# Kernel tuning notes

Hardware: AMD Instinct MI355X
Metric: run time of the kernel (lower is better)

## Reference

```python
"""Two layers of a bidirectional hybrid encoder trunk with parallel head groups.

Each layer: RMSNorm -> one combined input projection whose columns are split
among three token-mixer head groups that all read the same normalised input:
  A) bidirectional gated linear attention (GLA, chunked, low-rank per-key decay)
  B) bidirectional HGRN2 gated linear recurrence with state expansion and a
     learned per-layer forget-gate lower bound that grows with depth
  C) multi-head latent attention (low-rank q / kv latents, decoupled rotary key)
The three group outputs are concatenated over head groups and mapped by one
output projection, then a residual add; then RMSNorm -> SwiGLU FFN -> residual.
A final RMSNorm closes the trunk.

Inputs:  x (BATCH, SEQ, D_MODEL) float32, positions (BATCH, SEQ) int32, weights.
Output:  (BATCH, SEQ, D_MODEL).
"""
import jax, jax.numpy as jnp
from jax import lax
import numpy as np

D_MODEL = 2048
BATCH = 2
SEQ = 16384
DEPTH = 2

GLA_HEADS = 4
GLA_DK = 64
GLA_DV = 128
GLA_GATE_RANK = 16
GLA_GATE_TEMP = 16.0
HGRN_HEADS = 4
HGRN_DK = 128
HGRN_DV = 128
MLA_HEADS = 8
MLA_Q_RANK = 512
MLA_KV_RANK = 512
MLA_NOPE = 128
MLA_ROPE = 64
MLA_DV = 128
ROPE_THETA = 10000.0
GLA_WIDTH = GLA_HEADS * GLA_DV
HGRN_WIDTH = HGRN_HEADS * HGRN_DV
MLA_WIDTH = MLA_HEADS * MLA_DV
MIX_WIDTH = GLA_WIDTH + HGRN_WIDTH + MLA_WIDTH
IN_SPLITS = (
    GLA_HEADS * GLA_DK,
    GLA_HEADS * GLA_DK,
    GLA_WIDTH,
    GLA_GATE_RANK,
    GLA_GATE_RANK,
    GLA_WIDTH,
    HGRN_HEADS * HGRN_DK,
    HGRN_HEADS * HGRN_DK,
    HGRN_HEADS * HGRN_DK,
    HGRN_WIDTH,
    HGRN_WIDTH,
    MLA_Q_RANK,
    MLA_KV_RANK,
    MLA_ROPE,
)
D_IN = sum(IN_SPLITS)
D_FF = ((8 * D_MODEL // 3 + 255) // 256) * 256
CHUNK = 64
Q_BLOCK = 128
EPS = 1e-6


def rmsnorm(x, g):
    xf = x.astype(jnp.float32)
    y = xf * lax.rsqrt(jnp.mean(xf * xf, axis=-1, keepdims=True) + EPS) * g.astype(jnp.float32)
    return y.astype(x.dtype)


def to_heads(a, n_heads):
    b, t, _ = a.shape
    return a.reshape(b, t, n_heads, -1).transpose(0, 2, 1, 3).astype(jnp.float32)


def chunk_gated_scan(q, k, v, log_g):
    """S_t = diag(exp(log_g_t)) S_{t-1} + k_t^T v_t ; o_t = q_t S_t, chunkwise.
    q, k, log_g: (B, H, T, dk); v: (B, H, T, dv); float32."""
    b, h, t, dk = q.shape
    dv = v.shape[-1]
    n = t // CHUNK

    def to_chunks(a):
        return a.reshape(b, h, n, CHUNK, a.shape[-1]).transpose(2, 0, 1, 3, 4)

    qc, kc, vc = to_chunks(q), to_chunks(k), to_chunks(v)
    gc = jnp.cumsum(to_chunks(log_g), axis=3)
    mask = jnp.tril(jnp.ones((CHUNK, CHUNK), dtype=bool))

    def step(state, inp):
        q_, k_, v_, g_ = inp
        diff = g_[:, :, :, None, :] - g_[:, :, None, :, :]
        decay = jnp.exp(jnp.where(mask[:, :, None], diff, -jnp.inf))
        att = jnp.einsum('bhid,bhjd,bhijd->bhij', q_, k_, decay)
        o = (jnp.einsum('bhij,bhjv->bhiv', att, v_)
             + jnp.einsum('bhid,bhdv->bhiv', q_ * jnp.exp(g_), state))
        g_last = g_[:, :, -1:, :]
        k_dec = k_ * jnp.exp(g_last - g_)
        state = (state * jnp.exp(g_last[:, :, 0, :])[..., None]
                 + jnp.einsum('bhjd,bhjv->bhdv', k_dec, v_))
        return state, o

    s0 = jnp.zeros((b, h, dk, dv), jnp.float32)
    _, o = lax.scan(step, s0, (qc, kc, vc, gc))
    return o.transpose(1, 2, 0, 3, 4).reshape(b, h, t, dv)


def bidir_gated(q, k_f, k_b, v, lg_f, lg_b):
    def flip(a):
        return jnp.flip(a, axis=2)
    o_f = chunk_gated_scan(q, k_f, v, lg_f)
    o_b = flip(chunk_gated_scan(flip(q), flip(k_b), flip(v), flip(lg_b)))
    return o_f + o_b


def gated_out_norm(o, u_g, gain, n_heads):
    b, h, t, dv = o.shape
    o = o.transpose(0, 2, 1, 3)
    g = u_g.astype(jnp.float32).reshape(b, t, h, dv)
    return (rmsnorm(o, gain) * jax.nn.silu(g)).reshape(b, t, h * dv)


def gla_mixer(u_q, u_k, u_v, u_af, u_ab, u_g, gate_up, gate_bias, out_norm):
    q = to_heads(u_q, GLA_HEADS) * (GLA_DK ** -0.5)
    k = to_heads(u_k, GLA_HEADS)
    v = to_heads(u_v, GLA_HEADS)

    def log_decay(u_a, d):
        z = u_a.astype(jnp.float32) @ gate_up[d].astype(jnp.float32) + gate_bias[d].astype(jnp.float32)
        return to_heads(jax.nn.log_sigmoid(z) / GLA_GATE_TEMP, GLA_HEADS)

    o = bidir_gated(q, k, k, v, log_decay(u_af, 0), log_decay(u_ab, 1))
    return gated_out_norm(o, u_g, out_norm, GLA_HEADS).astype(u_q.dtype)


def hgrn2_mixer(u_q, u_ff, u_fb, u_i, u_g, lower_bound, out_norm):
    q = to_heads(jax.nn.silu(u_q.astype(jnp.float32)), HGRN_HEADS)
    v = to_heads(u_i, HGRN_HEADS)

    def gates(u_f, lb):
        z = to_heads(u_f, HGRN_HEADS)
        lb = lb.reshape(1, HGRN_HEADS, 1, HGRN_DK)
        key = (1.0 - lb) * jax.nn.sigmoid(-z)
        log_f = jnp.logaddexp(jnp.log(lb), jnp.log1p(-lb) + jax.nn.log_sigmoid(z))
        return key, log_f

    k_f, lf_f = gates(u_ff, lower_bound[0])
    k_b, lf_b = gates(u_fb, lower_bound[1])
    o = bidir_gated(q, k_f, k_b, v, lf_f, lf_b)
    return gated_out_norm(o, u_g, out_norm, HGRN_HEADS).astype(u_q.dtype)


def rope(x, cos, sin):
    x1, x2 = jnp.split(x, 2, axis=-1)
    return jnp.concatenate([x1 * cos - x2 * sin, x2 * cos + x1 * sin], axis=-1)


def mla_mixer(u_cq, u_ckv, u_kr, cos, sin, qa_norm, w_qb, kva_norm, w_kvb):
    b, t, _ = u_cq.shape
    dqk = MLA_NOPE + MLA_ROPE
    q = (rmsnorm(u_cq, qa_norm) @ w_qb).reshape(b, t, MLA_HEADS, dqk)
    q_rope = rope(q[..., MLA_NOPE:], cos[:, :, None, :], sin[:, :, None, :])
    q = jnp.concatenate([q[..., :MLA_NOPE], q_rope], axis=-1)
    kv = (rmsnorm(u_ckv, kva_norm) @ w_kvb).reshape(b, t, MLA_HEADS, MLA_NOPE + MLA_DV)
    k_rope = rope(u_kr, cos, sin)
    k = jnp.concatenate(
        [kv[..., :MLA_NOPE], jnp.broadcast_to(k_rope[:, :, None, :], (b, t, MLA_HEADS, MLA_ROPE))], axis=-1)
    kh = k.transpose(0, 2, 1, 3)
    vh = kv[..., MLA_NOPE:].transpose(0, 2, 1, 3)
    scale = dqk ** -0.5
    nb = t // Q_BLOCK
    qb = q.reshape(b, nb, Q_BLOCK, MLA_HEADS, dqk).transpose(1, 0, 3, 2, 4)

    def attend(qi):
        s = jnp.einsum('bhqd,bhkd->bhqk', qi, kh).astype(jnp.float32) * scale
        p = jax.nn.softmax(s, axis=-1).astype(vh.dtype)
        return jnp.einsum('bhqk,bhkd->bhqd', p, vh)

    o = lax.map(attend, qb)
    return o.transpose(1, 0, 3, 2, 4).reshape(b, t, MLA_WIDTH)


def swiglu(h, w1, w3, w2):
    return (jax.nn.silu(h @ w1) * (h @ w3)) @ w2


def setup_inputs(seed: int = 0) -> dict:
    key = jax.random.key(seed)
    ks = jax.random.split(key, 20)
    f32 = jnp.float32

    def nrm(k, shape, fan_in):
        return jax.random.normal(k, shape, f32) * (fan_in ** -0.5)

    def gain(k, shape):
        return 1.0 + 0.02 * jax.random.normal(k, shape, f32)

    x = jax.random.normal(ks[0], (BATCH, SEQ, D_MODEL), f32)
    offsets = jax.random.randint(ks[1], (BATCH, 1), 0, 4096)
    positions = (jnp.arange(SEQ, dtype=jnp.int32)[None, :] + offsets).astype(jnp.int32)
    return {
        "x": x,
        "positions": positions,
        "w_in": nrm(ks[2], (DEPTH, D_MODEL, D_IN), D_MODEL),
        "gla_gate_up": nrm(ks[3], (DEPTH, 2, GLA_GATE_RANK, GLA_HEADS * GLA_DK), GLA_GATE_RANK),
        "gla_gate_bias": 0.1 * jax.random.normal(ks[4], (DEPTH, 2, GLA_HEADS * GLA_DK), f32),
        "gla_out_norm": gain(ks[5], (DEPTH, GLA_DV)),
        "hgrn_lb_logits": 0.5 * jax.random.normal(ks[6], (2, DEPTH, HGRN_HEADS * HGRN_DK), f32),
        "hgrn_out_norm": gain(ks[7], (DEPTH, HGRN_DV)),
        "mla_qa_norm": gain(ks[8], (DEPTH, MLA_Q_RANK)),
        "mla_w_qb": nrm(ks[9], (DEPTH, MLA_Q_RANK, MLA_HEADS * (MLA_NOPE + MLA_ROPE)), MLA_Q_RANK),
        "mla_kva_norm": gain(ks[10], (DEPTH, MLA_KV_RANK)),
        "mla_w_kvb": nrm(ks[11], (DEPTH, MLA_KV_RANK, MLA_HEADS * (MLA_NOPE + MLA_DV)), MLA_KV_RANK),
        "w_out": nrm(ks[12], (DEPTH, MIX_WIDTH, D_MODEL), MIX_WIDTH),
        "norm_mix": gain(ks[13], (DEPTH, D_MODEL)),
        "norm_ffn": gain(ks[14], (DEPTH, D_MODEL)),
        "ffn_w1": nrm(ks[15], (DEPTH, D_MODEL, D_FF), D_MODEL),
        "ffn_w3": nrm(ks[16], (DEPTH, D_MODEL, D_FF), D_MODEL),
        "ffn_w2": nrm(ks[17], (DEPTH, D_FF, D_MODEL), D_FF),
        "norm_final": gain(ks[18], (D_MODEL,)),
    }


def reference(x, positions, w_in, gla_gate_up, gla_gate_bias, gla_out_norm, hgrn_lb_logits,
              hgrn_out_norm, mla_qa_norm, mla_w_qb, mla_kva_norm, mla_w_kvb, w_out,
              norm_mix, norm_ffn, ffn_w1, ffn_w3, ffn_w2, norm_final):
    inv_freq = 1.0 / (ROPE_THETA ** (jnp.arange(0, MLA_ROPE, 2, dtype=jnp.float32) / MLA_ROPE))
    ang = positions.astype(jnp.float32)[..., None] * inv_freq
    cos = jnp.cos(ang).astype(x.dtype)
    sin = jnp.sin(ang).astype(x.dtype)
    lb_cum = jnp.cumsum(jax.nn.softmax(hgrn_lb_logits.astype(jnp.float32), axis=1), axis=1)
    lower_bounds = lb_cum - lb_cum[:, :1]
    split_idx = np.cumsum(IN_SPLITS)[:-1].tolist()

    h = x
    for l in range(DEPTH):
        u = rmsnorm(h, norm_mix[l]) @ w_in[l]
        (gq, gk, gv, gaf, gab, gg, hq, hff, hfb, hi, hg, cq, ckv, kr) = jnp.split(u, split_idx, axis=-1)
        y_gla = gla_mixer(gq, gk, gv, gaf, gab, gg, gla_gate_up[l], gla_gate_bias[l], gla_out_norm[l])
        y_hgrn = hgrn2_mixer(hq, hff, hfb, hi, hg, lower_bounds[:, l], hgrn_out_norm[l])
        y_mla = mla_mixer(cq, ckv, kr, cos, sin, mla_qa_norm[l], mla_w_qb[l], mla_kva_norm[l], mla_w_kvb[l])
        mixed = jnp.concatenate([y_gla, y_hgrn, y_mla.astype(h.dtype)], axis=-1)
        h = h + mixed @ w_out[l]
        h = h + swiglu(rmsnorm(h, norm_ffn[l]), ffn_w1[l], ffn_w3[l], ffn_w2[l])
    return rmsnorm(h, norm_final)
```

## Files before the change

kernel.hip:

```cpp
#include <hip/hip_runtime.h>
#include <hip/hip_cooperative_groups.h>
#include <cstdint>
#include <cstdio>
namespace cg = cooperative_groups;
#ifndef PROBE_GEMM_REP
#define PROBE_GEMM_REP 1
#endif
#ifndef PROBE_SCAN_REP
#define PROBE_SCAN_REP 1
#endif
#ifndef PROBE_CVT_REP
#define PROBE_CVT_REP 1
#endif
#ifndef PROBE_ATT_REP
#define PROBE_ATT_REP 1
#endif
#ifndef PH_ATT
#define PH_ATT 1
#endif
#ifndef PH_S1
#define PH_S1 1
#endif
#ifndef PH_S2
#define PH_S2 1
#endif
#ifndef PH_S3
#define PH_S3 1
#endif
#ifndef PH_GEMM
#define PH_GEMM 63
#endif
#ifndef PH_MISC
#define PH_MISC 1
#endif

#define LAS __attribute__((address_space(3)))
typedef unsigned short bf16_t;
typedef short bf16x8 __attribute__((ext_vector_type(8)));
typedef short s16x4 __attribute__((ext_vector_type(4)));
typedef float f32x2 __attribute__((ext_vector_type(2)));
typedef float f32x4 __attribute__((ext_vector_type(4)));
typedef float f32x16 __attribute__((ext_vector_type(16)));
typedef unsigned u32x2 __attribute__((ext_vector_type(2)));
typedef unsigned u32x4 __attribute__((ext_vector_type(4)));

constexpr int NB = 2, T = 16384, M = NB * T, DM = 2048, DIN = 5216, DINP = 5376, DFF = 5632, DEPTH = 2;
constexpr int C_GQ = 0, C_GK = 256, C_GV = 512, C_GAF = 1024, C_GAB = 1040, C_GG = 1056, C_HQ = 1568, C_HFF = 2080, C_HFB = 2592, C_HI = 3104, C_HG = 3616,
              C_CQ = 4128, C_CKV = 4640, C_KR = 5152;
constexpr float EPS = 1e-6f;
constexpr int NCH = T / 64;
constexpr size_t MiB = 1048576;
constexpr size_t WS_WIN = 0, WS_WQB = 21 * MiB, WS_WKVB = WS_WQB + 3 * MiB / 2, WS_WOUT = WS_WKVB + 2 * MiB, WS_W13 = WS_WOUT + 8 * MiB, WS_W2 = WS_W13 + 44 * MiB;
constexpr size_t WS_XN = 99 * MiB, WS_U = 227 * MiB, WS_Q = 563 * MiB, WS_KN = 659 * MiB, WS_V = 723 * MiB, WS_KR = 787 * MiB, WS_SG = 791 * MiB, WS_SH = 855 * MiB,
                 WS_DG = 983 * MiB, WS_DH = 984 * MiB, WS_COS = 986 * MiB, WS_SIN = 990 * MiB, WS_LB = 994 * MiB, WS_BAR = 995 * MiB, WS_RSQ = WS_BAR + 16384, WS_END = 996 * MiB, WS_HB = WS_U, WS_HID = WS_U + 128 * MiB;
static_assert(WS_W2 + 22 * MiB <= WS_XN, "weights");
constexpr int LDS_BYTES = 131072 + 64;

struct KArgs { const void* in[19]; float* out; unsigned char* ws; };

__device__ __forceinline__ float bf2f(unsigned v) { return __uint_as_float(v << 16); }
__device__ __forceinline__ unsigned f2bf(float f) { unsigned u = __float_as_uint(f); return (u + 0x7fffu + ((u >> 16) & 1u)) >> 16; }
__device__ __forceinline__ unsigned pk2(float lo, float hi) { return f2bf(lo) | (f2bf(hi) << 16); }
typedef __bf16 bf16x2_t __attribute__((ext_vector_type(2)));
__device__ __forceinline__ unsigned cvt_pk_bf16(float lo, float hi) { f32x2 v = {lo, hi}; bf16x2_t b = __builtin_convertvector(v, bf16x2_t); return __builtin_bit_cast(unsigned, b); }
__device__ __forceinline__ float wave_sum(float v) {
#pragma unroll
    for (int o = 1; o < 64; o <<= 1) v += __shfl_xor(v, o);
    return v;
}
__device__ __forceinline__ unsigned char* opq(unsigned char* q) { asm volatile("" : "+s"(q)); return q; }
__device__ __forceinline__ int opaque_tid() { int t = threadIdx.x; asm volatile("" : "+v"(t)); return t; }
#define DBGF(ws_, cond_, bit_) do { if (cond_) atomicOr((unsigned*)((ws_) + WS_BAR) + 32, (unsigned)(bit_)); } while (0)
__device__ __forceinline__ bool badf(float v) { return !(fabsf(v) < 1e30f); }
__device__ __forceinline__ float sigmoid_(float z) { return __builtin_amdgcn_rcpf(1.f + __expf(-z)); }
__device__ __forceinline__ float silu_(float z) { return z * sigmoid_(z); }
__device__ __forceinline__ float logsigmoid_(float z) { return fminf(z, 0.f) - __logf(1.f + __expf(-fabsf(z))); }
__device__ __forceinline__ void unpack8(bf16x8 v, float* f) {
#pragma unroll
    for (int e = 0; e < 8; ++e) f[e] = bf2f((unsigned)(unsigned short)v[e]);
}
__device__ __forceinline__ bf16x8 pack8(const float* f) {
    u32x4 w = {cvt_pk_bf16(f[0], f[1]), cvt_pk_bf16(f[2], f[3]), cvt_pk_bf16(f[4], f[5]), cvt_pk_bf16(f[6], f[7])};
    return __builtin_bit_cast(bf16x8, w);
}

namespace pg8 {
#define PG8_LAS __attribute__((address_space(3)))
// ... 103 lines not shown
            PG8_STAGE(PG8_SB(1, 1), b3 + hstepB, voffB);
            PG8_WAIT_V(6); PG8_BAR; PG8_MMA(1, 1, At, B1); PG8_BAR;
            }
        }
        if constexpr (ALIGN_EPI) { if (wr == 0) PG8_BAR; }
        if constexpr (!Epi::AFTER_DRAIN) { E(acc, cur, wr, wc, fr, fq); S.done(cur); }
        if (!has_next) break;
#pragma unroll
        for (int a = 0; a < 2; ++a)
#pragma unroll
            for (int b = 0; b < 2; ++b)
#pragma unroll
                for (int m = 0; m < 4; ++m)
#pragma unroll
                    for (int n = 0; n < 2; ++n) acc[a][b][m][n] = (f32x4){0.f, 0.f, 0.f, 0.f};
        cur = nxt; cA = nA; cB = nB; ++ui;
        if constexpr (ALIGN_EPI) { if (wr == 1) PG8_BAR; }
    }
    PG8_WAIT_V(0);
    if constexpr (!ALIGN_EPI) { if (wr == 0) PG8_BAR; }
    PG8_BAR;
    if constexpr (Epi::AFTER_DRAIN) { E.fused(acc, cur, wr, wc, fr, fq, lds, wid, lane); S.done(cur); }
#undef PG8_SA
#undef PG8_SB
#undef PG8_STAGE
#undef PG8_LDA
#undef PG8_LDB
#undef PG8_MMA
#undef PG8_WAIT_V
#undef PG8_WAIT_L
#undef PG8_BAR
#undef PG8_SCHED
}
struct EpiU {
    static constexpr bool PERM = true, AFTER_DRAIN = false;
    bf16_t* O; int ldc; const float* rsq;
    __device__ __forceinline__ void operator()(const f32x4 (&acc)[2][2][4][2], const Unit& u, int wr, int wc, int fr, int fq) const {
        const int row0 = u.pm * BM + wr * 64 + fr, col0 = u.pn * BM + wc * 32 + 8 * fq;
        float rsv[2][4];
#pragma unroll
        for (int ai = 0; ai < 2; ++ai)
#pragma unroll
            for (int m = 0; m < 4; ++m) rsv[ai][m] = rsq[row0 + ai * HALF + m * 16];
#pragma unroll
        for (int ai = 0; ai < 2; ++ai)
#pragma unroll
            for (int m = 0; m < 4; ++m) { bf16_t* rowp = O + (size_t)(row0 + ai * HALF + m * 16) * ldc + col0;
                const float rs = rsqrtf(rsv[ai][m] * (1.f / DM) + EPS);
#pragma unroll
                for (int bj = 0; bj < 2; ++bj) { const f32x4 v0 = acc[ai][bj][m][0] * rs, v1 = acc[ai][bj][m][1] * rs;
                    u32x4 w; w.x = cvt_pk_bf16(v0[0], v0[1]); w.y = cvt_pk_bf16(v0[2], v0[3]); w.z = cvt_pk_bf16(v1[0], v1[1]); w.w = cvt_pk_bf16(v1[2], v1[3]);
                    *(u32x4*)(rowp + bj * HALF) = w; } }
    }
};
struct EpiQ {
    static constexpr bool PERM = true, AFTER_DRAIN = false;
    bf16_t* Q; const float* cs; const float* sn;
    __device__ __forceinline__ void operator()(const f32x4 (&acc)[2][2][4][2], const Unit& u, int wr, int wc, int fr, int fq) const {
        const int row0 = u.pm * BM + wr * 64 + fr;
#pragma unroll
        for (int ai = 0; ai < 2; ++ai) {
            f32x4 ccv[4][2], ssv[4][2];
#pragma unroll
            for (int m = 0; m < 4; ++m)
#pragma unroll
                for (int bj = 0; bj < 2; ++bj) { const int row = row0 + ai * HALF + m * 16, e = (u.pn * BM + bj * HALF + wc * 32 + 8 * fq) % 192, i0 = e >= 128 ? (e - 128) >> 1 : 0;
                    ccv[m][bj] = *(const f32x4*)(cs + (size_t)row * 32 + i0); ssv[m][bj] = *(const f32x4*)(sn + (size_t)row * 32 + i0); }
#pragma unroll
            for (int m = 0; m < 4; ++m) { const int row = row0 + ai * HALF + m * 16, b = row / T, t = row % T;
#pragma unroll
                for (int bj = 0; bj < 2; ++bj) { const int c = u.pn * BM + bj * HALF + wc * 32 + 8 * fq, hh = c / 192, e = c % 192;
                    const f32x4 v0 = acc[ai][bj][m][0], v1 = acc[ai][bj][m][1];
                    float vals[8] = {v0[0], v0[1], v0[2], v0[3], v1[0], v1[1], v1[2], v1[3]};
                    if (e >= 128) { const f32x4 cc = ccv[m][bj], ss = ssv[m][bj];
#pragma unroll
                        for (int p = 0; p < 4; ++p) { const float x1 = vals[2 * p], x2 = vals[2 * p + 1]; vals[2 * p] = x1 * cc[p] - x2 * ss[p]; vals[2 * p + 1] = x2 * cc[p] + x1 * ss[p]; } }
                    constexpr float QS = 0.07216878364870322f * 1.4426950408889634f;
#pragma unroll
                    for (int p_ = 0; p_ < 8; ++p_) vals[p_] *= QS;
                    u32x4 w; w.x = cvt_pk_bf16(vals[0], vals[1]); w.y = cvt_pk_bf16(vals[2], vals[3]); w.z = cvt_pk_bf16(vals[4], vals[5]); w.w = cvt_pk_bf16(vals[6], vals[7]);
                    *(u32x4*)(Q + ((size_t)(b * 8 + hh) * T + t) * 192 + e) = w; } } }
    }
};
struct EpiKV {
    static constexpr bool PERM = true, AFTER_DRAIN = false;
    bf16_t* KN; bf16_t* V;
    __device__ __forceinline__ void operator()(const f32x4 (&acc)[2][2][4][2], const Unit& u, int wr, int wc, int fr, int fq) const {
        const int row0 = u.pm * BM + wr * 64 + fr, e = wc * 32 + 8 * fq;
#pragma unroll
        for (int ai = 0; ai < 2; ++ai)
#pragma unroll
            for (int m = 0; m < 4; ++m) { const int row = row0 + ai * HALF + m * 16, b = row / T, t = row % T;
                const size_t off = ((size_t)(b * 8 + u.pn) * T + t) * 128 + e;
#pragma unroll
                for (int bj = 0; bj < 2; ++bj) { const f32x4 v0 = acc[ai][bj][m][0], v1 = acc[ai][bj][m][1];
                    u32x4 w; w.x = cvt_pk_bf16(v0[0], v0[1]); w.y = cvt_pk_bf16(v0[2], v0[3]); w.z = cvt_pk_bf16(v1[0], v1[1]); w.w = cvt_pk_bf16(v1[2], v1[3]);
                    *(u32x4*)((bj ? V : KN) + off) = w; } }
    }
};
struct EpiSwi {
    static constexpr bool PERM = false, AFTER_DRAIN = false;
    bf16_t* H; const float* rsq;
    __device__ __forceinline__ void operator()(const f32x4 (&acc)[2][2][4][2], const Unit& u, int wr, int wc, int fr, int fq) const {
        const int row0 = u.pm * BM + wr * 64 + fr;
        float rsv[2][4];
#pragma unroll
        for (int ai = 0; ai < 2; ++ai)
#pragma unroll
            for (int m = 0; m < 4; ++m) rsv[ai][m] = rsq[row0 + ai * HALF + m * 16];
#pragma unroll
        for (int ai = 0; ai < 2; ++ai)
#pragma unroll
            for (int m = 0; m < 4; ++m) { bf16_t* rowp = H + (size_t)(row0 + ai * HALF + m * 16) * DFF;
                const float rs = rsqrtf(rsv[ai][m] * (1.f / DM) + EPS);
#pragma unroll
                for (int bj = 0; bj < 2; ++bj) { const f32x4 a = acc[ai][bj][m][0] * rs, g = acc[ai][bj][m][1] * rs;
                    const int col = 16 * (8 * u.pn + 4 * bj + wc) + 4 * fq;
                    u32x2 w; w.x = cvt_pk_bf16(silu_(a[0]) * g[0], silu_(a[1]) * g[1]); w.y = cvt_pk_bf16(silu_(a[2]) * g[2], silu_(a[3]) * g[3]);
                    *(u32x2*)(rowp + col) = w; } }
    }
};
struct EpiRes {
    static constexpr bool PERM = false, AFTER_DRAIN = false;
    const float* base; float* out; bf16_t* hb; float* rsq;
    __device__ __forceinline__ void operator()(const f32x4 (&acc)[2][2][4][2], const Unit& u, int wr, int wc, int fr, int fq) const {
        const int row0 = u.pm * BM + wr * 64 + fr, col0 = u.pn * BM + wc * 32 + 4 * fq;
#pragma unroll
        for (int ai = 0; ai < 2; ++ai) {
            f32x4 bs[4][2][2];
#pragma unroll
            for (int m = 0; m < 4; ++m) { const size_t off = (size_t)(row0 + ai * HALF + m * 16) * DM + col0;
#pragma unroll
                for (int bj = 0; bj < 2; ++bj)
#pragma unroll
                    for (int n = 0; n < 2; ++n) bs[m][bj][n] = *(const f32x4*)(base + off + bj * HALF + n * 16); }
#pragma unroll
            for (int m = 0; m < 4; ++m) { const size_t off = (size_t)(row0 + ai * HALF + m * 16) * DM + col0; float ss = 0.f;
#pragma unroll
                for (int bj = 0; bj < 2; ++bj)
#pragma unroll
                    for (int n = 0; n < 2; ++n) { const f32x4 o = bs[m][bj][n] + acc[ai][bj][m][n];
                        *(f32x4*)(out + off + bj * HALF + n * 16) = o;
                        u32x2 w; w.x = cvt_pk_bf16(o[0], o[1]); w.y = cvt_pk_bf16(o[2], o[3]); *(u32x2*)(hb + off + bj * HALF + n * 16) = w;
                        ss += (o[0] * o[0] + o[1] * o[1]) + (o[2] * o[2] + o[3] * o[3]); }
                ss += __shfl_xor(ss, 16); ss += __shfl_xor(ss, 32);
                if (fq == 0) unsafeAtomicAdd(rsq + row0 + ai * HALF + m * 16, ss); } }
    }
};

}
namespace att {
constexpr int KVBLK = 64;
constexpr float SCALE = 0.07216878364870322f;
constexpr float THR = 8.f;
constexpr int SHM_V = KVBLK * 128 * 2, SHM_K = KVBLK * 192 * 2;
#ifndef ATT_SDEPTH
#define ATT_SDEPTH 1
#endif
constexpr int SDEPTH = ATT_SDEPTH;
#define KSWZ(row, colB) ((row) * 384 + ((colB) ^ (((row) & 7) << 4)))
#define SBAR() __builtin_amdgcn_sched_barrier(0)
__device__ __forceinline__ int crow(int r, int hi) { return (r & 3) + 8 * (r >> 2) + 4 * hi; }
__device__ __forceinline__ unsigned cvtpk(float lo, float hi) { return cvt_pk_bf16(lo, hi); }
template <bool FIRST>
__device__ __forceinline__ void partialSM(f32x16& p0, f32x16& p1, float& m_reg, float& alpha) {
  constexpr float THR2 = THR * 1.4426950408889634f;
  float pmax = p0[0];
#pragma unroll
  for (int r = 1; r < 16; ++r) pmax = fmaxf(pmax, p0[r]);
#pragma unroll
  for (int r = 0; r < 16; ++r) pmax = fmaxf(pmax, p1[r]);
  { auto rr = __builtin_amdgcn_permlane32_swap(__float_as_uint(pmax), __float_as_uint(pmax), false, false);
    pmax = fmaxf(__uint_as_float(rr[0]), __uint_as_float(rr[1])); }
  if (!FIRST && __builtin_expect(__all(pmax <= THR2), 1)) { alpha = 1.f; }
  else { const float d = FIRST ? pmax : fmaxf(pmax, 0.f); alpha = FIRST ? 1.f : __builtin_amdgcn_exp2f(-d); m_reg += d;
#pragma unroll
    for (int r = 0; r < 16; ++r) p0[r] -= d;
#pragma unroll
    for (int r = 0; r < 16; ++r) p1[r] -= d; }
// ... 384 lines not shown
            const float gt = gtv[it][r];
            const float yv = o[it][r] * rstd * gain * silu_(gt);
            mix[(tok0 + i) * DM + (TYPE ? 512 : 0) + h * 128 + wid * 16 + fr] = (bf16_t)f2bf(yv); }
}
}
__device__ __forceinline__ void rmsnorm_rows_bf16(const float* src, const float* gain, bf16_t* dst) {
    const int tid = opaque_tid(), lane = tid & 63, gw = blockIdx.x * 8 + (tid >> 6), ngw = gridDim.x * 8;
    for (int m = gw; m < M; m += ngw) {
        const f32x4* xr = (const f32x4*)(src + (size_t)m * DM) + lane;
        f32x4 v[8]; float s = 0.f;
#pragma unroll
        for (int j = 0; j < 8; ++j) { v[j] = xr[64 * j]; s += (v[j][0] * v[j][0] + v[j][1] * v[j][1]) + (v[j][2] * v[j][2] + v[j][3] * v[j][3]); }
        const float rstd = rsqrtf(wave_sum(s) * (1.f / DM) + EPS);
        u32x2* o8 = (u32x2*)(dst + (size_t)m * DM) + lane;
#pragma unroll
        for (int j = 0; j < 8; ++j) { const f32x4 g = ((const f32x4*)gain)[lane + 64 * j];
            u32x2 w; w.x = cvt_pk_bf16(v[j][0] * rstd * g[0], v[j][1] * rstd * g[1]); w.y = cvt_pk_bf16(v[j][2] * rstd * g[2], v[j][3] * rstd * g[3]); o8[64 * j] = w; }
    }
}
__device__ __forceinline__ void cast_rows_bf16(const float* src, bf16_t* dst, float* rsq) {
    const int tid = opaque_tid(), lane = tid & 63, gw = blockIdx.x * 8 + (tid >> 6), ngw = gridDim.x * 8;
    for (int m = gw; m < M; m += ngw) {
        const f32x4* xr = (const f32x4*)(src + (size_t)m * DM) + lane;
        f32x4 v[8]; float s = 0.f;
#pragma unroll
        for (int j = 0; j < 8; ++j) { v[j] = xr[64 * j]; s += (v[j][0] * v[j][0] + v[j][1] * v[j][1]) + (v[j][2] * v[j][2] + v[j][3] * v[j][3]); }
        s = wave_sum(s);
        if (lane == 0) rsq[m] = s;
        u32x2* o8 = (u32x2*)(dst + (size_t)m * DM) + lane;
#pragma unroll
        for (int j = 0; j < 8; ++j) { u32x2 w; w.x = cvt_pk_bf16(v[j][0], v[j][1]); w.y = cvt_pk_bf16(v[j][2], v[j][3]); o8[64 * j] = w; }
    }
}
__device__ __forceinline__ void rmsnorm_rows_f32_inplace(float* buf, const float* gain) {
    const int tid = opaque_tid(), lane = tid & 63, gw = blockIdx.x * 8 + (tid >> 6), ngw = gridDim.x * 8;
    for (int m = gw; m < M; m += ngw) {
        f32x4* xr = (f32x4*)(buf + (size_t)m * DM) + lane;
        f32x4 v[8]; float s = 0.f;
#pragma unroll
        for (int j = 0; j < 8; ++j) { v[j] = xr[64 * j]; s += (v[j][0] * v[j][0] + v[j][1] * v[j][1]) + (v[j][2] * v[j][2] + v[j][3] * v[j][3]); }
        const float rstd = rsqrtf(wave_sum(s) * (1.f / DM) + EPS);
#pragma unroll
        for (int j = 0; j < 8; ++j) { const f32x4 g = ((const f32x4*)gain)[lane + 64 * j]; xr[64 * j] = v[j] * rstd * g; }
    }
}
__device__ __forceinline__ void convert_weights(const KArgs& a, int l, LAS unsigned char* lds) {
    unsigned char* const wsb = opq(a.ws);
    const int tid = opaque_tid();
    LAS float* tile = (LAS float*)lds;
    constexpr int I_IN = 32 * 84, I_QB = 8 * 24, I_KVB = 8 * 32, I_OUT = 32 * 32, I_13 = 32 * 176, I_2 = 88 * 32, NIT = I_IN + I_QB + I_KVB + I_OUT + I_13 + I_2;
    for (int it = blockIdx.x; it < NIT; it += gridDim.x) {
        int r = it, mode = 0, N, K, nkt; const float* w0; const float* w1 = nullptr; const float* gk = nullptr; bf16_t* WT;
        if (r < I_IN) { w0 = (const float*)a.in[2] + (size_t)l * DM * DIN; N = DIN; K = DM; nkt = 32; gk = (const float*)a.in[13] + l * DM; WT = (bf16_t*)(wsb + WS_WIN); }
        else if ((r -= I_IN) < I_QB) { w0 = (const float*)a.in[9] + (size_t)l * 512 * 1536; N = 1536; K = 512; nkt = 8; mode = 1; WT = (bf16_t*)(wsb + WS_WQB); }
        else if ((r -= I_QB) < I_KVB) { w0 = (const float*)a.in[11] + (size_t)l * 512 * 2048; N = 2048; K = 512; nkt = 8; WT = (bf16_t*)(wsb + WS_WKVB); }
        else if ((r -= I_KVB) < I_OUT) { w0 = (const float*)a.in[12] + (size_t)l * DM * DM; N = DM; K = DM; nkt = 32; WT = (bf16_t*)(wsb + WS_WOUT); }
        else if ((r -= I_OUT) < I_13) { w0 = (const float*)a.in[15] + (size_t)l * DM * DFF; w1 = (const float*)a.in[16] + (size_t)l * DM * DFF; N = DFF; K = DM; nkt = 32; mode = 2; gk = (const float*)a.in[14] + l * DM; WT = (bf16_t*)(wsb + WS_W13); }
        else { r -= I_13; w0 = (const float*)a.in[17] + (size_t)l * DFF * DM; N = DM; K = DFF; nkt = 88; WT = (bf16_t*)(wsb + WS_W2); }
        const int kt = r % nkt, rt = r / nkt, r0 = rt * 64, k0 = kt * 64;
        __syncthreads();
        if (mode == 1) {
#pragma unroll
            for (int e = 0; e < 8; ++e) { const int idx = tid + 512 * e, rl = idx & 63, kl = idx >> 6, rr = r0 + rl, k = k0 + kl;
                const int hh = rr / 192, ee = rr % 192; const int col = ee < 128 ? hh * 192 + ee : hh * 192 + 128 + ((ee - 128) & 1) * 32 + ((ee - 128) >> 1);
                tile[kl * 65 + rl] = w0[(size_t)k * N + col]; }
        } else {
// ... 102 lines not shown
        if ((++sp & 255u) == 0u) { if (xb_ld(&bar[XB_TMO])) break; if (sp > XB_SPIN_CAP) { atomicAdd(&bar[XB_TMO], 1u); break; } }
    }
    nloc = mine > 0u ? mine : 1u; nx = cnt > 0u ? cnt : 1u;
}

__device__ __forceinline__ void xcd_barrier(const XcdBarrier& b) {
    asm volatile("s_waitcnt vmcnt(0)" ::: "memory");
    __syncthreads();
    if (threadIdx.x == 0) {
        unsigned* bar = b.bar;
        __builtin_amdgcn_s_waitcnt(0);
        unsigned nloc = b.st[0], nx = b.st[1];
        if (nloc == 0u) { xcd_barrier_complete(bar, b.x, nloc, nx); b.st[0] = nloc; b.st[1] = nx; }
        const unsigned old = xb_add(&bar[XB_XSUB(b.x)], 1u);
        const unsigned gen = old / nloc;
        if (old + 1u == (gen + 1u) * nloc) {
            __builtin_amdgcn_fence(__ATOMIC_RELEASE, "agent");
            asm volatile("s_waitcnt vmcnt(0)" ::: "memory");
            const unsigned og = xb_add(&bar[XB_TOP], 1u);
            const unsigned tg = og / nx;
            if (og + 1u == (tg + 1u) * nx) xb_add(&bar[XB_TOPGEN], 1u);
            else XB_SPIN(xb_ld(&bar[XB_TOPGEN]) == tg, bar);
            __builtin_amdgcn_fence(__ATOMIC_ACQUIRE, "agent");
            xb_add(&bar[XB_XGEN(b.x)], 1u);
            asm volatile("s_waitcnt vmcnt(0)" ::: "memory");
        } else {
            XB_SPIN(xb_ld(&bar[XB_XGEN(b.x)]) == gen, bar);
            __builtin_amdgcn_fence(__ATOMIC_ACQUIRE, "agent");
            asm volatile("s_waitcnt vmcnt(0)" ::: "memory");
        }
    }
    __syncthreads();
}
__global__ void __launch_bounds__(512, 2) mega_fwd(KArgs a) {
    extern __shared__ __attribute__((aligned(16))) unsigned char smem[];
    cg::grid_group grid = cg::this_grid();
    LAS unsigned char* lds = (LAS unsigned char*)smem;
    const int G = gridDim.x, bx = blockIdx.x;
    const float* x = (const float*)a.in[0];
    grid.sync();
    if (threadIdx.x < 16) ((LAS unsigned*)(lds + 131072))[threadIdx.x] = 0u;
    __syncthreads();
    (void)xcd_barrier_post((unsigned*)(a.ws + WS_BAR), (volatile LAS unsigned*)(lds + 131072));
#define GBAR() do { XcdBarrier xb_; xb_.bar = (unsigned*)(opq(a.ws) + WS_BAR); xb_.x = xb_xcc_id(); xb_.st = (volatile LAS unsigned*)(lds + 131072); xcd_barrier(xb_); } while (0)

#if PH_MISC
    tables_phase(a);
    convert_weights(a, 0, lds);
#if PROBE_CVT_REP > 1
    convert_weights(a, 0, lds);
#endif
#endif
    { float* rz = (float*)(opq(a.ws) + WS_RSQ); for (int z_ = bx * 512 + opaque_tid(); z_ < 4 * M; z_ += G * 512) rz[z_] = 0.f; }
    cast_rows_bf16(x, (bf16_t*)(opq(a.ws) + WS_XN), (float*)(opq(a.ws) + WS_RSQ) + 4 * M);
    GBAR();
#pragma unroll 1
    for (int l = 0; l < DEPTH; ++l) {
        if (l > 0) {
#if PH_MISC
            convert_weights(a, l, lds);
#if PROBE_CVT_REP > 1
            convert_weights(a, l, lds);
#endif
#endif
            GBAR();
        }
        { pg8::Gemm g{(const bf16_t*)(opq(a.ws) + WS_XN), (const bf16_t*)(opq(a.ws) + WS_WIN), M, DINP, DM, DM, DM}; pg8::StaticOrder S; S.init(M, DINP, G, bx);
          pg8::EpiU E{(bf16_t*)(opq(a.ws) + WS_U), DINP, (const float*)(opq(a.ws) + WS_RSQ) + (size_t)(l == 0 ? 4 : 2 + (l - 1)) * M};
          __syncthreads(); if (PH_GEMM & 1) pg8::gemm_phase<pg8::EpiU, pg8::StaticOrder, true, true>(lds, g, S, E);
#if PROBE_GEMM_REP > 1
          __syncthreads(); if (PH_GEMM & 1) pg8::gemm_phase<pg8::EpiU, pg8::StaticOrder, true, true>(lds, g, S, E);
#endif
 }
        GBAR();
#if PH_MISC
        mla_prep(a, l);
#endif
#if PH_S1
        for (int it = bx; it < 4096; it += G) scan::pass1_item<1>(a, l, it, lds);
        for (int it = bx; it < 4096; it += G) scan::pass1_item<0>(a, l, it, lds);
#if PROBE_SCAN_REP > 1
        for (int it = bx; it < 4096; it += G) scan::pass1_item<1>(a, l, it, lds);
        for (int it = bx; it < 4096; it += G) scan::pass1_item<0>(a, l, it, lds);
#endif
#endif
        GBAR();
#if PH_S2
        for (int t = bx * 512 + opaque_tid(); t < 131072; t += G * 512) scan::pass2_triple(a, t);
#endif
        { pg8::Gemm g{(const bf16_t*)(opq(a.ws) + WS_U) + C_CQ, (const bf16_t*)(opq(a.ws) + WS_WQB), M, 1536, 512, DINP, 512}; pg8::StaticOrder S; S.init(M, 1536, G, bx);
          pg8::EpiQ E{(bf16_t*)(opq(a.ws) + WS_Q), (const float*)(opq(a.ws) + WS_COS), (const float*)(opq(a.ws) + WS_SIN)};
          __syncthreads(); if (PH_GEMM & 2) pg8::gemm_phase<pg8::EpiQ, pg8::StaticOrder, true, true>(lds, g, S, E);
#if PROBE_GEMM_REP > 1
          __syncthreads(); if (PH_GEMM & 2) pg8::gemm_phase<pg8::EpiQ, pg8::StaticOrder, true, true>(lds, g, S, E);
#endif
 }
        { pg8::Gemm g{(const bf16_t*)(opq(a.ws) + WS_U) + C_CKV, (const bf16_t*)(opq(a.ws) + WS_WKVB), M, 2048, 512, DINP, 512}; pg8::StaticOrder S; S.init(M, 2048, G, bx);
          pg8::EpiKV E{(bf16_t*)(opq(a.ws) + WS_KN), (bf16_t*)(opq(a.ws) + WS_V)};
          __syncthreads(); if (PH_GEMM & 4) pg8::gemm_phase<pg8::EpiKV, pg8::StaticOrder, true, true>(lds, g, S, E);
#if PROBE_GEMM_REP > 1
          __syncthreads(); if (PH_GEMM & 4) pg8::gemm_phase<pg8::EpiKV, pg8::StaticOrder, true, true>(lds, g, S, E);
#endif
 }
        GBAR();
        { const bool x8 = (G % 8) == 0; const int xcd = bx & 7, slot = bx >> 3, nslot = G >> 3;
          for (int pr = 0; pr < (x8 ? 2 : 16); ++pr) { const int p = x8 ? xcd + 8 * pr : pr, b = p >> 3, h = p & 7;
            for (int qb = x8 ? slot : bx; qb < 64; qb += x8 ? nslot : G) {
              const bf16_t* Qb = (const bf16_t*)(opq(a.ws) + WS_Q) + ((size_t)(b * 8 + h) * T + (size_t)qb * 256) * 192;
              const bf16_t* Kn = (const bf16_t*)(opq(a.ws) + WS_KN) + (size_t)(b * 8 + h) * T * 128;
              const bf16_t* Kr = (const bf16_t*)(opq(a.ws) + WS_KR) + (size_t)b * T * 64;
              const bf16_t* Vh = (const bf16_t*)(opq(a.ws) + WS_V) + (size_t)(b * 8 + h) * T * 128;
              bf16_t* Ob = (bf16_t*)(opq(a.ws) + WS_XN) + ((size_t)b * T + (size_t)qb * 256) * DM + 1024 + h * 128;
#if PH_ATT
              for (int rep_ = 0; rep_ < PROBE_ATT_REP; ++rep_) att::attn_unit(Qb, Kn, Kr, Vh, Ob, (char*)smem);
#else
              { const int t_ = opaque_tid(); bf16_t* zp = Ob + (size_t)(t_ >> 1) * DM + (t_ & 1) * 64; (void)Qb; (void)Kn; (void)Kr; (void)Vh;
                for (int z_ = 0; z_ < 8; ++z_) *(u32x4*)(zp + z_ * 8) = (u32x4){0u, 0u, 0u, 0u}; }
#endif
 } } }
#if PH_S3
        for (int it = bx; it < 2048; it += G) scan::pass3_item<1>(a, l, it, lds);
        for (int it = bx; it < 2048; it += G) scan::pass3_item<0>(a, l, it, lds);
#if PROBE_SCAN_REP > 1
        for (int it = bx; it < 2048; it += G) scan::pass3_item<1>(a, l, it, lds);
        for (int it = bx; it < 2048; it += G) scan::pass3_item<0>(a, l, it, lds);
#endif
#else
        { bf16_t* mz = (bf16_t*)(opq(a.ws) + WS_XN); for (size_t z_ = (size_t)bx * 512 + opaque_tid(); z_ < (size_t)M * 128; z_ += (size_t)G * 512) *(u32x4*)(mz + (z_ >> 7) * DM + (z_ & 127) * 8) = (u32x4){0u, 0u, 0u, 0u}; }
#endif
        GBAR();
        { pg8::Gemm g{(const bf16_t*)(opq(a.ws) + WS_XN), (const bf16_t*)(opq(a.ws) + WS_WOUT), M, DM, DM, DM, DM}; pg8::StaticOrder S; S.init(M, DM, G, bx);
          pg8::EpiRes E{l == 0 ? x : (const float*)a.out, a.out, (bf16_t*)(opq(a.ws) + WS_HB), (float*)(opq(a.ws) + WS_RSQ) + (size_t)l * M};
          __syncthreads(); if (PH_GEMM & 8) pg8::gemm_phase<pg8::EpiRes, pg8::StaticOrder, true, true>(lds, g, S, E); }
        GBAR();
        { pg8::Gemm g{(const bf16_t*)(opq(a.ws) + WS_HB), (const bf16_t*)(opq(a.ws) + WS_W13), M, 2 * DFF, DM, DM, DM}; pg8::StaticOrder S; S.init(M, 2 * DFF, G, bx);
          pg8::EpiSwi E{(bf16_t*)(opq(a.ws) + WS_HID), (const float*)(opq(a.ws) + WS_RSQ) + (size_t)l * M};
          __syncthreads(); if (PH_GEMM & 16) pg8::gemm_phase<pg8::EpiSwi, pg8::StaticOrder, true, true>(lds, g, S, E);
#if PROBE_GEMM_REP > 1
          __syncthreads(); if (PH_GEMM & 16) pg8::gemm_phase<pg8::EpiSwi, pg8::StaticOrder, true, true>(lds, g, S, E);
#endif
 }
        GBAR();
        { pg8::Gemm g{(const bf16_t*)(opq(a.ws) + WS_HID), (const bf16_t*)(opq(a.ws) + WS_W2), M, DM, DFF, DFF, DFF}; pg8::StaticOrder S; S.init(M, DM, G, bx);
          pg8::EpiRes E{(const float*)a.out, a.out, (bf16_t*)(opq(a.ws) + WS_XN), (float*)(opq(a.ws) + WS_RSQ) + (size_t)(2 + l) * M};
          __syncthreads(); if (PH_GEMM & 32) pg8::gemm_phase<pg8::EpiRes, pg8::StaticOrder, true, true>(lds, g, S, E); }
        GBAR();
    }
    rmsnorm_rows_f32_inplace(a.out, (const float*)a.in[18]);
}

extern "C" void kernel_launch(void* const* d_in, const int* in_sizes, int n_in, void* d_out, int out_size, void* d_ws, size_t ws_size, hipStream_t stream) {
    static int grid = 0;
    if (grid == 0) {
        if (n_in != 19 || out_size != M * DM || ws_size < WS_END) { fprintf(stderr, "kernel_launch: unexpected shapes (n_in %d out %d ws %zu)\n", n_in, out_size, ws_size); grid = -1; return; }
        int dev = 0, cus = 0, per_cu = 0;
        hipGetDevice(&dev); hipDeviceGetAttribute(&cus, hipDeviceAttributeMultiprocessorCount, dev);
        if (hipFuncSetAttribute((const void*)mega_fwd, hipFuncAttributeMaxDynamicSharedMemorySize, LDS_BYTES) != hipSuccess) { fprintf(stderr, "kernel_launch: hipFuncSetAttribute failed\n"); grid = -1; return; }
        if (hipOccupancyMaxActiveBlocksPerMultiprocessor(&per_cu, (const void*)mega_fwd, 512, LDS_BYTES) != hipSuccess || per_cu < 1) { fprintf(stderr, "kernel_launch: occupancy query says %d\n", per_cu); per_cu = 1; }
        (void)hipGetLastError();
        grid = cus * (per_cu > 1 ? 1 : per_cu);
    }
    if (grid < 0) return;
    KArgs a{};
    for (int i = 0; i < 19; ++i) a.in[i] = d_in[i];
    a.out = (float*)d_out; a.ws = (unsigned char*)d_ws;
    if (hipMemsetAsync((char*)d_ws + WS_BAR, 0, 16384, stream) != hipSuccess) { fprintf(stderr, "kernel_launch: memset failed\n"); return; }
    void* args[] = {&a};
    hipError_t e = hipLaunchCooperativeKernel((const void*)mega_fwd, dim3(grid), dim3(512), args, LDS_BYTES, stream);
    if (e != hipSuccess) fprintf(stderr, "kernel_launch: cooperative launch failed: %s (grid %d)\n", hipGetErrorString(e), grid);
}
```

Baseline: 13.74 ms.

## Keep residual stream in bf16 and replace atomic row sums with slot reductions

Residual epilogues now write only bf16 copies of the hidden state instead of an fp32 output plus a bf16 copy. The FFN residual reads the bf16 post-attention state, and between layers the state is parked in the output buffer reinterpreted as bf16. Per-row sum-of-squares atomics are replaced by per-tile slot writes, reduced later in a separate pass that adds one grid barrier per layer. This cuts fp32 global traffic and atomic contention, at the cost of a bf16-rounded residual stream (lower precision) and an extra reduction phase plus barrier.

```diff
diff --git a/kernel.hip b/kernel.hip
--- a/kernel.hip
+++ b/kernel.hip
@@ -52,7 +52,7 @@
 constexpr size_t MiB = 1048576;
 constexpr size_t WS_WIN = 0, WS_WQB = 21 * MiB, WS_WKVB = WS_WQB + 3 * MiB / 2, WS_WOUT = WS_WKVB + 2 * MiB, WS_W13 = WS_WOUT + 8 * MiB, WS_W2 = WS_W13 + 44 * MiB;
 constexpr size_t WS_XN = 99 * MiB, WS_U = 227 * MiB, WS_Q = 563 * MiB, WS_KN = 659 * MiB, WS_V = 723 * MiB, WS_KR = 787 * MiB, WS_SG = 791 * MiB, WS_SH = 855 * MiB,
-                 WS_DG = 983 * MiB, WS_DH = 984 * MiB, WS_COS = 986 * MiB, WS_SIN = 990 * MiB, WS_LB = 994 * MiB, WS_BAR = 995 * MiB, WS_RSQ = WS_BAR + 16384, WS_END = 996 * MiB, WS_HB = WS_U, WS_HID = WS_U + 128 * MiB;
+                 WS_DG = 983 * MiB, WS_DH = 984 * MiB, WS_COS = 986 * MiB, WS_SIN = 990 * MiB, WS_LB = 994 * MiB, WS_BAR = 995 * MiB, WS_RSQ = WS_BAR + 16384, WS_SLOT = 996 * MiB, WS_END = 1012 * MiB, WS_HB = WS_U, WS_HID = WS_U + 128 * MiB;
 static_assert(WS_W2 + 22 * MiB <= WS_XN, "weights");
 constexpr int LDS_BYTES = 131072 + 64;
 
@@ -222,16 +222,23 @@
 #undef PG8_BAR
 #undef PG8_SCHED
 }
+__device__ __forceinline__ float row_stat(const float* plain, const float* slots, int row, int fq) {
+    if (plain) return plain[row];
+    const f32x4 a = *(const f32x4*)(slots + (size_t)row * 32 + fq * 8), b = *(const f32x4*)(slots + (size_t)row * 32 + fq * 8 + 4);
+    float s = ((a[0] + a[1]) + (a[2] + a[3])) + ((b[0] + b[1]) + (b[2] + b[3]));
+    s += __shfl_xor(s, 16); s += __shfl_xor(s, 32);
+    return s;
+}
 struct EpiU {
     static constexpr bool PERM = true, AFTER_DRAIN = false;
-    bf16_t* O; int ldc; const float* rsq;
+    bf16_t* O; int ldc; const float* rsq; const float* slots;
     __device__ __forceinline__ void operator()(const f32x4 (&acc)[2][2][4][2], const Unit& u, int wr, int wc, int fr, int fq) const {
         const int row0 = u.pm * BM + wr * 64 + fr, col0 = u.pn * BM + wc * 32 + 8 * fq;
         float rsv[2][4];
 #pragma unroll
         for (int ai = 0; ai < 2; ++ai)
 #pragma unroll
-            for (int m = 0; m < 4; ++m) rsv[ai][m] = rsq[row0 + ai * HALF + m * 16];
+            for (int m = 0; m < 4; ++m) rsv[ai][m] = row_stat(rsq, slots, row0 + ai * HALF + m * 16, fq);
 #pragma unroll
         for (int ai = 0; ai < 2; ++ai)
 #pragma unroll
@@ -290,14 +297,14 @@
 };
 struct EpiSwi {
     static constexpr bool PERM = false, AFTER_DRAIN = false;
-    bf16_t* H; const float* rsq;
+    bf16_t* H; const float* rsq; const float* slots;
     __device__ __forceinline__ void operator()(const f32x4 (&acc)[2][2][4][2], const Unit& u, int wr, int wc, int fr, int fq) const {
         const int row0 = u.pm * BM + wr * 64 + fr;
         float rsv[2][4];
 #pragma unroll
         for (int ai = 0; ai < 2; ++ai)
 #pragma unroll
-            for (int m = 0; m < 4; ++m) rsv[ai][m] = rsq[row0 + ai * HALF + m * 16];
+            for (int m = 0; m < 4; ++m) rsv[ai][m] = row_stat(rsq, slots, row0 + ai * HALF + m * 16, fq);
 #pragma unroll
         for (int ai = 0; ai < 2; ++ai)
 #pragma unroll
@@ -312,29 +319,47 @@
 };
 struct EpiRes {
     static constexpr bool PERM = false, AFTER_DRAIN = false;
-    const float* base; float* out; bf16_t* hb; float* rsq;
+    const void* base; int base_f32; bf16_t* h1; bf16_t* h2; float* rsq;
     __device__ __forceinline__ void operator()(const f32x4 (&acc)[2][2][4][2], const Unit& u, int wr, int wc, int fr, int fq) const {
         const int row0 = u.pm * BM + wr * 64 + fr, col0 = u.pn * BM + wc * 32 + 4 * fq;
 #pragma unroll
         for (int ai = 0; ai < 2; ++ai) {
             f32x4 bs[4][2][2];
-#pragma unroll
-            for (int m = 0; m < 4; ++m) { const size_t off = (size_t)(row0 + ai * HALF + m * 16) * DM + col0;
+            if (base_f32) {
+#pragma unroll
+                for (int m = 0; m < 4; ++m) { const size_t off = (size_t)(row0 + ai * HALF + m * 16) * DM + col0;
+#pragma unroll
+                    for (int bj = 0; bj < 2; ++bj)
+#pragma unroll
+                        for (int n = 0; n < 2; ++n) bs[m][bj][n] = *(const f32x4*)((const float*)base + off + bj * HALF + n * 16); }
+            } else {
+                u32x2 bw[4][2][2];
+#pragma unroll
+                for (int m = 0; m < 4; ++m) { const size_t off = (size_t)(row0 + ai * HALF + m * 16) * DM + col0;
+#pragma unroll
+                    for (int bj = 0; bj < 2; ++bj)
+#pragma unroll
+                        for (int n = 0; n < 2; ++n) bw[m][bj][n] = *(const u32x2*)((const bf16_t*)base + off + bj * HALF + n * 16); }
+#pragma unroll
+                for (int m = 0; m < 4; ++m)
+#pragma unroll
+                    for (int bj = 0; bj < 2; ++bj)
+#pragma unroll
+                        for (int n = 0; n < 2; ++n) { const u32x2 w = bw[m][bj][n];
+                            bs[m][bj][n] = (f32x4){__uint_as_float(w.x << 16), __uint_as_float(w.x & 0xffff0000u), __uint_as_float(w.y << 16), __uint_as_float(w.y & 0xffff0000u)}; }
+            }
+#pragma unroll
+            for (int m = 0; m < 4; ++m) { const size_t off = (size_t)(row0 + ai * HALF + m * 16) * DM + col0; float ss = 0.f;
 #pragma unroll
                 for (int bj = 0; bj < 2; ++bj)
 #pragma unroll
-                    for (int n = 0; n < 2; ++n) bs[m][bj][n] = *(const f32x4*)(base + off + bj * HALF + n * 16); }
-#pragma unroll
-            for (int m = 0; m < 4; ++m) { const size_t off = (size_t)(row0 + ai * HALF + m * 16) * DM + col0; float ss = 0.f;
-#pragma unroll
-                for (int bj = 0; bj < 2; ++bj)
-#pragma unroll
                     for (int n = 0; n < 2; ++n) { const f32x4 o = bs[m][bj][n] + acc[ai][bj][m][n];
-                        *(f32x4*)(out + off + bj * HALF + n * 16) = o;
-                        u32x2 w; w.x = cvt_pk_bf16(o[0], o[1]); w.y = cvt_pk_bf16(o[2], o[3]); *(u32x2*)(hb + off + bj * HALF + n * 16) = w;
+                        u32x2 w; w.x = cvt_pk_bf16(o[0], o[1]); w.y = cvt_pk_bf16(o[2], o[3]);
+                        *(u32x2*)(h1 + off + bj * HALF + n * 16) = w;
+                        if (h2) *(u32x2*)(h2 + off + bj * HALF + n * 16) = w;
                         ss += (o[0] * o[0] + o[1] * o[1]) + (o[2] * o[2] + o[3] * o[3]); }
                 ss += __shfl_xor(ss, 16); ss += __shfl_xor(ss, 32);
-                if (fq == 0) unsafeAtomicAdd(rsq + row0 + ai * HALF + m * 16, ss); } }
+                if (fq == 0) rsq[(size_t)(row0 + ai * HALF + m * 16) * 32 + u.pn * 4 + wc] = ss; } }
     }
 };
 
@@ -785,6 +810,23 @@
         for (int j = 0; j < 8; ++j) { u32x2 w; w.x = cvt_pk_bf16(v[j][0], v[j][1]); w.y = cvt_pk_bf16(v[j][2], v[j][3]); o8[64 * j] = w; }
     }
 }
+__device__ __forceinline__ void rmsnorm_rows_bf16_to_f32(const bf16_t* src, const float* gain, float* dst) {
+    const int tid = opaque_tid(), lane = tid & 63, gw = blockIdx.x * 8 + (tid >> 6), ngw = gridDim.x * 8;
+    for (int m = gw; m < M; m += ngw) {
+        const bf16x8* xr = (const bf16x8*)(src + (size_t)m * DM) + lane;
+        float v[4][8]; float s = 0.f;
+#pragma unroll
+        for (int j = 0; j < 4; ++j) { unpack8(xr[64 * j], v[j]);
+#pragma unroll
+            for (int e = 0; e < 8; ++e) s += v[j][e] * v[j][e]; }
+        const float rstd = rsqrtf(wave_sum(s) * (1.f / DM) + EPS);
+#pragma unroll
+        for (int j = 0; j < 4; ++j) { const int c = (lane + 64 * j) * 8; const f32x4 g0 = *(const f32x4*)(gain + c), g1 = *(const f32x4*)(gain + c + 4);
+            f32x4 o0 = {v[j][0] * rstd * g0[0], v[j][1] * rstd * g0[1], v[j][2] * rstd * g0[2], v[j][3] * rstd * g0[3]};
+            f32x4 o1 = {v[j][4] * rstd * g1[0], v[j][5] * rstd * g1[1], v[j][6] * rstd * g1[2], v[j][7] * rstd * g1[3]};
+            *(f32x4*)(dst + (size_t)m * DM + c) = o0; *(f32x4*)(dst + (size_t)m * DM + c + 4) = o1; }
+    }
+}
 __device__ __forceinline__ void rmsnorm_rows_f32_inplace(float* buf, const float* gain) {
     const int tid = opaque_tid(), lane = tid & 63, gw = blockIdx.x * 8 + (tid >> 6), ngw = gridDim.x * 8;
     for (int m = gw; m < M; m += ngw) {
@@ -953,6 +995,13 @@
     }
     __syncthreads();
 }
+__device__ __forceinline__ void reduce_slots(const float* slots, float* rsq) {
+    for (int row = blockIdx.x * 512 + opaque_tid(); row < M; row += gridDim.x * 512) {
+        const f32x4* s4 = (const f32x4*)(slots + (size_t)row * 32); float s = 0.f;
+#pragma unroll
+        for (int j = 0; j < 8; ++j) { const f32x4 v = s4[j]; s += (v[0] + v[1]) + (v[2] + v[3]); }
+        rsq[row] = s; }
+}
 __global__ void __launch_bounds__(512, 2) mega_fwd(KArgs a) {
     extern __shared__ __attribute__((aligned(16))) unsigned char smem[];
     cg::grid_group grid = cg::this_grid();
@@ -972,7 +1021,6 @@
     convert_weights(a, 0, lds);
 #endif
 #endif
-    { float* rz = (float*)(opq(a.ws) + WS_RSQ); for (int z_ = bx * 512 + opaque_tid(); z_ < 4 * M; z_ += G * 512) rz[z_] = 0.f; }
     cast_rows_bf16(x, (bf16_t*)(opq(a.ws) + WS_XN), (float*)(opq(a.ws) + WS_RSQ) + 4 * M);
     GBAR();
 #pragma unroll 1
@@ -980,6 +1028,7 @@
         if (l > 0) {
 #if PH_MISC
             convert_weights(a, l, lds);
+            reduce_slots((const float*)(opq(a.ws) + WS_SLOT) + (size_t)(2 + (l - 1)) * M * 32, (float*)(opq(a.ws) + WS_RSQ) + (size_t)(2 + (l - 1)) * M);
 #if PROBE_CVT_REP > 1
             convert_weights(a, l, lds);
 #endif
@@ -987,7 +1036,7 @@
             GBAR();
         }
         { pg8::Gemm g{(const bf16_t*)(opq(a.ws) + WS_XN), (const bf16_t*)(opq(a.ws) + WS_WIN), M, DINP, DM, DM, DM}; pg8::StaticOrder S; S.init(M, DINP, G, bx);
-          pg8::EpiU E{(bf16_t*)(opq(a.ws) + WS_U), DINP, (const float*)(opq(a.ws) + WS_RSQ) + (size_t)(l == 0 ? 4 : 2 + (l - 1)) * M};
+          pg8::EpiU E{(bf16_t*)(opq(a.ws) + WS_U), DINP, (const float*)(opq(a.ws) + WS_RSQ) + (size_t)(l == 0 ? 4 : 2 + (l - 1)) * M, nullptr};
           __syncthreads(); if (PH_GEMM & 1) pg8::gemm_phase<pg8::EpiU, pg8::StaticOrder, true, true>(lds, g, S, E);
 #if PROBE_GEMM_REP > 1
           __syncthreads(); if (PH_GEMM & 1) pg8::gemm_phase<pg8::EpiU, pg8::StaticOrder, true, true>(lds, g, S, E);
@@ -1051,11 +1100,13 @@
 #endif
         GBAR();
         { pg8::Gemm g{(const bf16_t*)(opq(a.ws) + WS_XN), (const bf16_t*)(opq(a.ws) + WS_WOUT), M, DM, DM, DM, DM}; pg8::StaticOrder S; S.init(M, DM, G, bx);
-          pg8::EpiRes E{l == 0 ? x : (const float*)a.out, a.out, (bf16_t*)(opq(a.ws) + WS_HB), (float*)(opq(a.ws) + WS_RSQ) + (size_t)l * M};
+          pg8::EpiRes E{l == 0 ? (const void*)x : (const void*)a.out, l == 0 ? 1 : 0, (bf16_t*)(opq(a.ws) + WS_HB), nullptr, (float*)(opq(a.ws) + WS_SLOT) + (size_t)l * M * 32};
           __syncthreads(); if (PH_GEMM & 8) pg8::gemm_phase<pg8::EpiRes, pg8::StaticOrder, true, true>(lds, g, S, E); }
         GBAR();
+        reduce_slots((const float*)(opq(a.ws) + WS_SLOT) + (size_t)l * M * 32, (float*)(opq(a.ws) + WS_RSQ) + (size_t)l * M);
+        GBAR();
         { pg8::Gemm g{(const bf16_t*)(opq(a.ws) + WS_HB), (const bf16_t*)(opq(a.ws) + WS_W13), M, 2 * DFF, DM, DM, DM}; pg8::StaticOrder S; S.init(M, 2 * DFF, G, bx);
-          pg8::EpiSwi E{(bf16_t*)(opq(a.ws) + WS_HID), (const float*)(opq(a.ws) + WS_RSQ) + (size_t)l * M};
+          pg8::EpiSwi E{(bf16_t*)(opq(a.ws) + WS_HID), (const float*)(opq(a.ws) + WS_RSQ) + (size_t)l * M, nullptr};
           __syncthreads(); if (PH_GEMM & 16) pg8::gemm_phase<pg8::EpiSwi, pg8::StaticOrder, true, true>(lds, g, S, E);
 #if PROBE_GEMM_REP > 1
           __syncthreads(); if (PH_GEMM & 16) pg8::gemm_phase<pg8::EpiSwi, pg8::StaticOrder, true, true>(lds, g, S, E);
@@ -1063,11 +1114,11 @@
  }
         GBAR();
         { pg8::Gemm g{(const bf16_t*)(opq(a.ws) + WS_HID), (const bf16_t*)(opq(a.ws) + WS_W2), M, DM, DFF, DFF, DFF}; pg8::StaticOrder S; S.init(M, DM, G, bx);
-          pg8::EpiRes E{(const float*)a.out, a.out, (bf16_t*)(opq(a.ws) + WS_XN), (float*)(opq(a.ws) + WS_RSQ) + (size_t)(2 + l) * M};
+          pg8::EpiRes E{(const void*)(opq(a.ws) + WS_HB), 0, (bf16_t*)(opq(a.ws) + WS_XN), l + 1 < DEPTH ? (bf16_t*)a.out : nullptr, (float*)(opq(a.ws) + WS_SLOT) + (size_t)(2 + l) * M * 32};
           __syncthreads(); if (PH_GEMM & 32) pg8::gemm_phase<pg8::EpiRes, pg8::StaticOrder, true, true>(lds, g, S, E); }
         GBAR();
     }
-    rmsnorm_rows_f32_inplace(a.out, (const float*)a.in[18]);
+    rmsnorm_rows_bf16_to_f32((const bf16_t*)(opq(a.ws) + WS_XN), (const float*)a.in[18], a.out);
 }
 
 extern "C" void kernel_launch(void* const* d_in, const int* in_sizes, int n_in, void* d_out, int out_size, void* d_ws, size_t ws_size, hipStream_t stream) {
```

Result: no change. 13.51 ms (-1.7%).
